# Optimization experiments

Measured on AMD Instinct MI355X. Metric: run time of the kernel, lower is better.

The kernel has to match this reference:

```python
"""Hybrid decoder trunk: DEPTH layers, each with three parallel causal token mixers and a dense SwiGLU channel mixer.

Per layer:
  h = RMSNorm(x); one combined input projection h @ w_in gives the columns of all mixers plus three branch gates.
  A: multi-scale causal mean pooling (windows 2/4/8/16 over four channel groups) minus the token, per-group linear map, per-channel scale.
  B: stick-breaking attention (no softmax, no positions, strictly causal), swept in 128-query blocks.
  C: HGRN2 gated linear recurrence with state expansion (chunkwise scan), per-layer forget lower bound, head RMSNorm and swish output gate.
  Each branch is projected to D_MODEL, merged by per-channel sigmoid gates, then one output projection and a residual add.
  Then RMSNorm + SwiGLU FFN + residual, then a per-layer input embedding p[i] projected to D_MODEL, gated by sigmoid(RMSNorm(x) @ W) and added.
Final RMSNorm.

Inputs:  x (BATCH, SEQ, D_MODEL) float32, p (DEPTH, BATCH, SEQ, 256) float32, stacked per-layer weights.
Output:  (BATCH, SEQ, D_MODEL).
"""
import jax, jax.numpy as jnp
from jax import lax
import numpy as np

D_MODEL = 2048
BATCH = 4
SEQ = 2048
DEPTH = 2

POOL_WIDTH = D_MODEL // 4
POOL_WINDOWS = (2, 4, 8, 16)
POOL_GROUPS = len(POOL_WINDOWS)
POOL_GROUP_DIM = POOL_WIDTH // POOL_GROUPS
SB_HEAD_DIM = 128
SB_WIDTH = D_MODEL // 2
SB_HEADS = SB_WIDTH // SB_HEAD_DIM
Q_BLOCK = 128
HG_HEAD_DIM = 128
HG_WIDTH = D_MODEL // 4
HG_HEADS = HG_WIDTH // HG_HEAD_DIM
HG_CHUNK = 64
LB_FLOOR = 1e-20
N_BRANCH = 3
D_FF = -(-8 * D_MODEL // (3 * 256)) * 256
PLE_DIM = 256
EPS = 1e-6

IN_SPLITS = (POOL_WIDTH, SB_WIDTH, SB_WIDTH, SB_WIDTH,
             HG_WIDTH, HG_WIDTH, HG_WIDTH, HG_WIDTH, N_BRANCH * D_MODEL)
IN_COLS = sum(IN_SPLITS)


def rms_norm(x, g):
    xf = x.astype(jnp.float32)
    y = xf * lax.rsqrt(jnp.mean(xf * xf, axis=-1, keepdims=True) + EPS)
    return (y * g.astype(jnp.float32)).astype(x.dtype)


def pool_mixer(u, w_group, scale):
    """u (B,S,POOL_WIDTH) -> (B,S,POOL_WIDTH). Trailing-window means via cumulative sums."""
    B, S, _ = u.shape
    ug = u.reshape(B, S, POOL_GROUPS, POOL_GROUP_DIM).astype(jnp.float32)
    c = jnp.cumsum(ug, axis=1)
    pos = jnp.arange(S)
    means = []
    for gi, w in enumerate(POOL_WINDOWS):
        cp = jnp.pad(c[:, :, gi], ((0, 0), (w, 0), (0, 0)))
        win_sum = cp[:, w:w + S] - cp[:, :S]
        cnt = jnp.minimum(pos + 1, w).astype(jnp.float32)
        means.append(win_sum / cnt[None, :, None])
    mean = jnp.stack(means, axis=2)
    mixed = (mean - ug).astype(u.dtype)
    y = jnp.einsum('bsgc,gcd->bsgd', mixed, w_group)
    return y.reshape(B, S, POOL_WIDTH) * scale


def stick_breaking_attention(q, k, v):
    """q,k,v (B,H,S,Dh). A[t,s] = beta_ts * prod_{s<j<t}(1-beta_tj), s<t, beta = sigmoid(q.k/sqrt(d))."""
    S = q.shape[2]
    scale = SB_HEAD_DIM ** -0.5
    outs = []
    for blk in range(S // Q_BLOCK):
        q0 = blk * Q_BLOCK
        kend = q0 + Q_BLOCK
        qb = q[:, :, q0:kend]
        kb = k[:, :, :kend]
        vb = v[:, :, :kend]
        z = jnp.einsum('bhtd,bhsd->bhts', qb, kb).astype(jnp.float32) * scale
        tpos = q0 + jnp.arange(Q_BLOCK)
        spos = jnp.arange(kend)
        mask = spos[None, :] < tpos[:, None]
        log_1mb = jnp.where(mask, jax.nn.log_sigmoid(-z), 0.0)
        later = lax.cumsum(log_1mb, axis=3, reverse=True) - log_1mb
        a = jnp.where(mask, jnp.exp(jax.nn.log_sigmoid(z) + later), 0.0)
        outs.append(jnp.einsum('bhts,bhsd->bhtd', a.astype(v.dtype), vb))
    return jnp.concatenate(outs, axis=2)


def hgrn2_recurrence(q, k, v, log_f):
    """S_t = diag(f_t) S_{t-1} + k_t v_t^T (k = 1-f), o_t = S_t^T q_t. Inputs (B,H,S,D) float32."""
    B, H, S, Dk = q.shape
    Dv = v.shape[-1]
    n = S // HG_CHUNK

    def to_chunks(a):
        return a.reshape(B, H, n, HG_CHUNK, a.shape[-1]).transpose(2, 0, 1, 3, 4)

    qc, kc, vc, fc = to_chunks(q), to_chunks(k), to_chunks(v), to_chunks(log_f)
    causal = jnp.tril(jnp.ones((HG_CHUNK, HG_CHUNK), dtype=bool))[:, :, None]

    def step(state, inp):
        qi, ki, vi, fi = inp
        b = jnp.cumsum(fi, axis=2)
        o_inter = jnp.einsum('bhtk,bhkv->bhtv', qi * jnp.exp(b), state)
        diff = b[:, :, :, None, :] - b[:, :, None, :, :]
        decay = jnp.where(causal, jnp.exp(jnp.minimum(diff, 0.0)), 0.0)
        scores = jnp.einsum('bhtk,bhsk,bhtsk->bhts', qi, ki, decay)
        o_intra = jnp.einsum('bhts,bhsv->bhtv', scores, vi)
        b_last = b[:, :, -1:, :]
        k_dec = ki * jnp.exp(b_last - b)
        new_state = state * jnp.exp(b_last[:, :, 0, :, None]) + jnp.einsum('bhsk,bhsv->bhkv', k_dec, vi)
        return new_state, o_inter + o_intra

    state0 = jnp.zeros((B, H, Dk, Dv), jnp.float32)
    _, ys = lax.scan(step, state0, (qc, kc, vc, fc))
    return ys.transpose(1, 2, 0, 3, 4).reshape(B, H, S, Dv)


def setup_inputs(seed: int = 0) -> dict:
    key = jax.random.key(seed)
    ks = jax.random.split(key, 20)
    f32 = jnp.float32

    def dense(k, shape, fan_in):
        return jax.random.normal(k, shape, f32) * (fan_in ** -0.5)

    def gain(k, shape):
        return 1.0 + 0.02 * jax.random.normal(k, shape, f32)

    return {
        "x": jax.random.normal(ks[0], (BATCH, SEQ, D_MODEL), f32),
        "p": jax.random.normal(ks[1], (DEPTH, BATCH, SEQ, PLE_DIM), f32),
        "norm_mix": gain(ks[2], (DEPTH, D_MODEL)),
        "w_in": dense(ks[3], (DEPTH, D_MODEL, IN_COLS), D_MODEL),
        "pool_w": dense(ks[4], (DEPTH, POOL_GROUPS, POOL_GROUP_DIM, POOL_GROUP_DIM), POOL_GROUP_DIM),
        "pool_scale": gain(ks[5], (DEPTH, POOL_WIDTH)),
        "hg_lb": 0.1 * jax.random.normal(ks[6], (DEPTH, HG_WIDTH), f32),
        "hg_norm": gain(ks[7], (DEPTH, HG_WIDTH)),
        "w_br_pool": dense(ks[8], (DEPTH, POOL_WIDTH, D_MODEL), POOL_WIDTH),
        "w_br_sb": dense(ks[9], (DEPTH, SB_WIDTH, D_MODEL), SB_WIDTH),
        "w_br_hg": dense(ks[10], (DEPTH, HG_WIDTH, D_MODEL), HG_WIDTH),
        "w_out": dense(ks[11], (DEPTH, D_MODEL, D_MODEL), D_MODEL),
        "norm_ffn": gain(ks[12], (DEPTH, D_MODEL)),
        "w_gate_up": dense(ks[13], (DEPTH, D_MODEL, 2 * D_FF), D_MODEL),
        "w_down": dense(ks[14], (DEPTH, D_FF, D_MODEL), D_FF),
        "norm_ple": gain(ks[15], (DEPTH, D_MODEL)),
        "w_ple_gate": dense(ks[16], (DEPTH, D_MODEL, D_MODEL), D_MODEL),
        "w_ple_proj": dense(ks[17], (DEPTH, PLE_DIM, D_MODEL), PLE_DIM),
        "norm_final": gain(ks[18], (D_MODEL,)),
    }


def reference(x, p, norm_mix, w_in, pool_w, pool_scale, hg_lb, hg_norm, w_br_pool, w_br_sb, w_br_hg,
              w_out, norm_ffn, w_gate_up, w_down, norm_ple, w_ple_gate, w_ple_proj, norm_final):
    B, S, _ = x.shape
    split_points = [int(c) for c in np.cumsum(IN_SPLITS)[:-1]]

    def heads(t, n):
        return t.reshape(B, S, n, -1).transpose(0, 2, 1, 3)

    def merge(t):
        return t.transpose(0, 2, 1, 3).reshape(B, S, -1)

    lb_sm = jax.nn.softmax(hg_lb.astype(jnp.float32), axis=0)
    lower_bounds = jnp.cumsum(lb_sm, axis=0) - lb_sm[0:1]

    for i in range(DEPTH):
        h = rms_norm(x, norm_mix[i])
        proj = h @ w_in[i]
        u_pool, sq, sk, sv, zf, hv, hq, og, gl = jnp.split(proj, split_points, axis=-1)

        y_pool = pool_mixer(u_pool, pool_w[i], pool_scale[i])

        y_sb = merge(stick_breaking_attention(heads(sq, SB_HEADS), heads(sk, SB_HEADS), heads(sv, SB_HEADS)))

        lb = jnp.clip(lower_bounds[i], 0.0, 1.0)
        zf32 = zf.astype(jnp.float32)
        log_f = jnp.logaddexp(jnp.log(jnp.maximum(lb, LB_FLOOR)),
                              jnp.log1p(-jnp.minimum(lb, 1.0 - 1e-6)) + jax.nn.log_sigmoid(zf32))
        k_in = (1.0 - lb) * jax.nn.sigmoid(-zf32)
        q_hg = jax.nn.silu(hq.astype(jnp.float32))
        o = hgrn2_recurrence(heads(q_hg, HG_HEADS), heads(k_in, HG_HEADS),
                             heads(hv.astype(jnp.float32), HG_HEADS), heads(log_f, HG_HEADS))
        o = o * lax.rsqrt(jnp.mean(o * o, axis=-1, keepdims=True) + EPS)
        y_hg = (merge(o) * hg_norm[i].astype(jnp.float32) * jax.nn.silu(og.astype(jnp.float32))).astype(x.dtype)

        gates = jax.nn.sigmoid(gl).reshape(B, S, N_BRANCH, D_MODEL)
        mixed = (gates[:, :, 0] * (y_pool @ w_br_pool[i])
                 + gates[:, :, 1] * (y_sb @ w_br_sb[i])
                 + gates[:, :, 2] * (y_hg @ w_br_hg[i]))
        x = x + mixed @ w_out[i]

        h = rms_norm(x, norm_ffn[i])
        g_ff, u_ff = jnp.split(h @ w_gate_up[i], 2, axis=-1)
        x = x + (jax.nn.silu(g_ff) * u_ff) @ w_down[i]

        ple_gate = jax.nn.sigmoid(rms_norm(x, norm_ple[i]) @ w_ple_gate[i])
        x = x + ple_gate * (p[i] @ w_ple_proj[i])

    return rms_norm(x, norm_final)
```

## Files before the change

kernel.hip:

```cpp
#include <hip/hip_runtime.h>
#include <hip/hip_cooperative_groups.h>
#include <cstdio>
#include <cstdint>
namespace cg = cooperative_groups;

#ifndef PHMASK
#define PHMASK 0xFFFF
#endif
#ifndef REP_MASK
#define REP_MASK 0
#endif
#ifndef EXTRA_SYNCS
#define EXTRA_SYNCS 0
#endif
#ifndef CHAIN_TWICE
#define CHAIN_TWICE 0
#endif
#ifndef MK_MULTI
#define MK_MULTI 0
#endif

typedef unsigned short bf16_t;
typedef short bf16x8 __attribute__((ext_vector_type(8)));
typedef short s16x4 __attribute__((ext_vector_type(4)));
// ... 338 lines not shown
};

constexpr int LDS_MISC = 131072, LDS_PSUM = 132096, LDS_BYTES = 132096 + 4096;
constexpr int PPL = 8;
constexpr int NPHASE = 2 + PPL * NLAYER;

struct Args { const float* in[19]; float* out; unsigned char* ws; int ph_lo, ph_hi; };

__device__ __forceinline__ float wave_sum(float v, int lane) {
#pragma unroll
    for (int o = 1; o < 64; o <<= 1) v += shflx(v, o, lane);
    return v;
}
template <bool F32OUT>
__device__ __forceinline__ void rmsnorm_rows(const float* X, const float* G, bf16_t* OB, float* OF) {
    const int tid_ = opaque_tid(); const int lane = tid_ & 63, gw = blockIdx.x * 8 + (tid_ >> 6), ngw = gridDim.x * 8;
    for (int row = gw; row < TT; row += ngw) {
        const f32x4* xr = (const f32x4*)(X + (size_t)row * DM) + lane;
        f32x4 v[8]; float s = 0.f;
#pragma unroll
        for (int j = 0; j < 8; ++j) { v[j] = xr[64 * j]; s += (v[j][0] * v[j][0] + v[j][1] * v[j][1]) + (v[j][2] * v[j][2] + v[j][3] * v[j][3]); }
        const float rstd = 1.0f / sqrtf(wave_sum(s, lane) * (1.0f / DM) + EPS);
#pragma unroll
        for (int j = 0; j < 8; ++j) { const f32x4 gg = ((const f32x4*)G)[lane + 64 * j]; const f32x4 y = v[j] * rstd * gg;
            if (F32OUT) ((f32x4*)(OF + (size_t)row * DM))[lane + 64 * j] = y;
            else { u32x2 w; w.x = cvt_pk_bf16(y[0], y[1]); w.y = cvt_pk_bf16(y[2], y[3]); ((u32x2*)(OB + (size_t)row * DM))[lane + 64 * j] = w; } }
    }
}

__device__ __forceinline__ void final_norm_rows(const bf16_t* XB, const float* SS, const float* G, float* OF) {
    const int tid_ = opaque_tid(); const int lane = tid_ & 63, gw = blockIdx.x * 8 + (tid_ >> 6), ngw = gridDim.x * 8;
    for (int row = gw; row < TT; row += ngw) {
        const float rstd = rstd_row(SS, row);
#pragma unroll
        for (int j = 0; j < 4; ++j) { const u32x4 w = ((const u32x4*)(XB + (size_t)row * DM))[lane + 64 * j];
            const f32x4 ga = ((const f32x4*)G)[2 * (lane + 64 * j)], gb = ((const f32x4*)G)[2 * (lane + 64 * j) + 1];
            f32x4 y0, y1; y0[0] = bflo(w.x) * rstd * ga[0]; y0[1] = bfhi(w.x) * rstd * ga[1]; y0[2] = bflo(w.y) * rstd * ga[2]; y0[3] = bfhi(w.y) * rstd * ga[3];
            y1[0] = bflo(w.z) * rstd * gb[0]; y1[1] = bfhi(w.z) * rstd * gb[1]; y1[2] = bflo(w.w) * rstd * gb[2]; y1[3] = bfhi(w.w) * rstd * gb[3];
            ((f32x4*)(OF + (size_t)row * DM))[2 * (lane + 64 * j)] = y0; ((f32x4*)(OF + (size_t)row * DM))[2 * (lane + 64 * j) + 1] = y1; }
    }
}
__device__ __forceinline__ void rows_bf16_ss(const float* X, bf16_t* OB, float* SSO) {
    const int tid_ = opaque_tid(); const int lane = tid_ & 63, gw = blockIdx.x * 8 + (tid_ >> 6), ngw = gridDim.x * 8;
    for (int row = gw; row < TT; row += ngw) {
        const f32x4* xr = (const f32x4*)(X + (size_t)row * DM) + lane; float s = 0.f;
#pragma unroll
        for (int j = 0; j < 8; ++j) { const f32x4 v = xr[64 * j]; s += (v[0] * v[0] + v[1] * v[1]) + (v[2] * v[2] + v[3] * v[3]);
            u32x2 w; w.x = cvt_pk_bf16(v[0], v[1]); w.y = cvt_pk_bf16(v[2], v[3]); ((u32x2*)(OB + (size_t)row * DM))[lane + 64 * j] = w; }
        s = wave_sum(s, lane); if (lane == 0) { float z = 0.f; asm volatile("" : "+v"(z)); *(f32x4*)(SSO + (size_t)row * 8) = (f32x4){s, z, z, z}; *(f32x4*)(SSO + (size_t)row * 8 + 4) = (f32x4){z, z, z, z}; }
    }
}
struct TJob { const float* src; const float* gain; bf16_t* dst; int N, ldd, k0, n0, drow0, dk0; };
__device__ __forceinline__ TJob tjob_decode(const Args& a, int it) {
    constexpr int C_IN = 16 * 92, C_BP = 4 * 16, C_BS = 8 * 16, C_BH = 4 * 16, C_OUT = 256, C_GU = 16 * 88, C_DN = 44 * 16, C_PG = 256, C_PP = 2 * 16;
    constexpr int PER_L = C_IN + C_BP + C_BS + C_BH + C_OUT + C_GU + C_DN + C_PG + C_PP;
    const int L = it / PER_L; int r = it - L * PER_L;
    unsigned char* wl = a.ws + WS_W0 + (size_t)L * WL_SIZE;
    TJob J; J.gain = nullptr; J.dk0 = 0; int nkb, gu = 0;
    if (r < C_IN) { J.src = a.in[3] + (size_t)L * DM * INC; J.N = INC; J.dst = (bf16_t*)(wl + WL_IN); J.ldd = DM; nkb = 16; J.gain = a.in[2] + (size_t)L * DM; }
    else if ((r -= C_IN) < C_BP) { J.src = a.in[8] + (size_t)L * 512 * DM; J.N = DM; J.dst = (bf16_t*)(wl + WL_BR); J.ldd = DM; nkb = 4; }
    else if ((r -= C_BP) < C_BS) { J.src = a.in[9] + (size_t)L * 1024 * DM; J.N = DM; J.dst = (bf16_t*)(wl + WL_BR); J.ldd = DM; J.dk0 = 512; nkb = 8; }
    else if ((r -= C_BS) < C_BH) { J.src = a.in[10] + (size_t)L * 512 * DM; J.N = DM; J.dst = (bf16_t*)(wl + WL_BR); J.ldd = DM; J.dk0 = 1536; nkb = 4; }
    else if ((r -= C_BH) < C_OUT) { J.src = a.in[11] + (size_t)L * DM * DM; J.N = DM; J.dst = (bf16_t*)(wl + WL_OUT); J.ldd = DM; nkb = 16; }
    else if ((r -= C_OUT) < C_GU) { J.src = a.in[13] + (size_t)L * DM * 2 * DFF; J.N = 2 * DFF; J.dst = (bf16_t*)(wl + WL_GU); J.ldd = DM; nkb = 16; gu = 1; J.gain = a.in[12] + (size_t)L * DM; }
    else if ((r -= C_GU) < C_DN) { J.src = a.in[14] + (size_t)L * DFF * DM; J.N = DM; J.dst = (bf16_t*)(wl + WL_DN); J.ldd = DFF; nkb = 44; }
    else if ((r -= C_DN) < C_PG) { J.src = a.in[16] + (size_t)L * DM * DM; J.N = DM; J.dst = (bf16_t*)(wl + WL_PG); J.ldd = DM; nkb = 16; J.gain = a.in[15] + (size_t)L * DM; }
    else { r -= C_PG; J.src = a.in[17] + (size_t)L * PLE * DM; J.N = DM; J.dst = (bf16_t*)(wl + WL_PP); J.ldd = PLE; nkb = 2; }
    const int nb = r / nkb, kb = r - nb * nkb;
    J.drow0 = nb * 128; if (gu) J.drow0 = nb < 44 ? 256 * nb : 256 * (nb - 44) + 128;
    J.k0 = kb * 128; J.n0 = nb * 128;
    return J;
}
__device__ __forceinline__ void tjob_load(const TJob& J, int tid, f32x4 (&v)[8]) {
#pragma unroll
    for (int p = 0; p < 8; ++p) { const int k = p * 16 + (tid >> 5), c = (tid & 31) * 4;
        v[p] = __builtin_nontemporal_load((const f32x4*)(J.src + (size_t)(J.k0 + k) * J.N + J.n0 + c)); if (J.gain) v[p] = v[p] * J.gain[J.k0 + k]; }
}
__device__ __forceinline__ void tjob_finish(const TJob& J, int tid, const f32x4 (&v)[8], float* sm) {
#pragma unroll
    for (int p = 0; p < 8; ++p) { const int k = p * 16 + (tid >> 5), c = (tid & 31) * 4; float* s = sm + k * 129 + c; s[0] = v[p][0]; s[1] = v[p][1]; s[2] = v[p][2]; s[3] = v[p][3]; }
    __syncthreads();
#pragma unroll
    for (int i = 0; i < 4; ++i) { const int item = tid + 512 * i, c = item & 15, n = item >> 4; const float* s = sm + (8 * c) * 129 + n;
        u32x4 w; w.x = cvt_pk_bf16(s[0], s[129]); w.y = cvt_pk_bf16(s[2 * 129], s[3 * 129]); w.z = cvt_pk_bf16(s[4 * 129], s[5 * 129]); w.w = cvt_pk_bf16(s[6 * 129], s[7 * 129]);
        *(u32x4*)(J.dst + (size_t)(J.drow0 + n) * J.ldd + J.dk0 + J.k0 + 8 * c) = w; }
    __syncthreads();
}

__device__ __forceinline__ void prologue_phase(const Args& a, unsigned char* lds) {
    float* sm = (float*)lds;
    constexpr int N_ITEMS = NLAYER * (16 * 92 + 4 * 16 + 8 * 16 + 4 * 16 + 256 + 16 * 88 + 44 * 16 + 256 + 2 * 16);
    {   const int tid = opaque_tid();
        int it = blockIdx.x;
        if (it < N_ITEMS) {
            TJob J = tjob_decode(a, it); f32x4 v[8]; tjob_load(J, tid, v);
            for (;;) {
                const int itn = it + gridDim.x; const bool more = itn < N_ITEMS;
                TJob Jn = J; f32x4 vn[8];
#pragma unroll
                for (int p = 0; p < 8; ++p) vn[p] = v[p];
                if (more) { Jn = tjob_decode(a, itn); tjob_load(Jn, tid, vn); }
                tjob_finish(J, tid, v, sm);
                if (!more) break;
                J = Jn; it = itn;
#pragma unroll
                for (int p = 0; p < 8; ++p) v[p] = vn[p];
            }
        }
    }
    { const f32x4* ps = (const f32x4*)a.in[1]; u32x2* pd = (u32x2*)(a.ws + WS_PB); const int n4 = NLAYER * TT * PLE / 4;
      for (int i = blockIdx.x * 512 + opaque_tid(); i < n4; i += gridDim.x * 512) { const f32x4 v = ps[i]; u32x2 w; w.x = cvt_pk_bf16(v[0], v[1]); w.y = cvt_pk_bf16(v[2], v[3]); pd[i] = w; } }
    rows_bf16_ss(a.in[0], (bf16_t*)(a.ws + WS_H), (float*)(a.ws + WS_X));
}

__device__ __forceinline__ void pool_unit(unsigned char* lds, int tile, int gi, int L, const Args& a) {
    float* Wl = (float*)lds; float* uw = Wl + 128 * 128; float* mx = uw + 47 * 128;
    const int tid = opaque_tid();
    const float* U = (const float*)(a.ws + WS_U);
    const float* PW = a.in[4] + ((size_t)L * 4 + gi) * 128 * 128;
    const int t0 = tile * 32, s0 = t0 & (SEQ - 1);
#pragma unroll
    for (int i = 0; i < 8; ++i) ((f32x4*)Wl)[tid + 512 * i] = ((const f32x4*)PW)[tid + 512 * i];
    for (int i = tid; i < 47 * 32; i += 512) { const int rr = i >> 5, c4 = i & 31; const int sp = s0 - 15 + rr;
        f32x4 v = (f32x4){0.f, 0.f, 0.f, 0.f};
        if (sp >= 0) v = *(const f32x4*)(U + (size_t)(t0 - 15 + rr) * 512 + gi * 128 + c4 * 4);
        ((f32x4*)uw)[i] = v; }
    __syncthreads();
    const int w = 2 << gi;
    for (int i = tid; i < 32 * 128; i += 512) { const int tt = i >> 7, c = i & 127; float s = 0.f;
        for (int j = 0; j < w; ++j) s += uw[(15 + tt - j) * 128 + c];
        const int cnt = min(s0 + tt + 1, w);
        mx[i] = s / (float)cnt - uw[(15 + tt) * 128 + c]; }
    __syncthreads();
    const int d = tid & 127, tg = tid >> 7;
    float acc[8];
#pragma unroll
    for (int j = 0; j < 8; ++j) acc[j] = 0.f;
    for (int c = 0; c < 128; c += 4) {
        const float w0 = Wl[c * 128 + d], w1 = Wl[(c + 1) * 128 + d], w2 = Wl[(c + 2) * 128 + d], w3 = Wl[(c + 3) * 128 + d];
#pragma unroll
        for (int j = 0; j < 8; ++j) { const f32x4 mv = *(const f32x4*)(mx + (tg * 8 + j) * 128 + c); acc[j] += mv[0] * w0 + mv[1] * w1 + mv[2] * w2 + mv[3] * w3; }
    }
    const float sc = a.in[5][(size_t)L * 512 + gi * 128 + d];
    bf16_t* Y = (bf16_t*)(a.ws + WS_Y);
#pragma unroll
    for (int j = 0; j < 8; ++j) Y[(size_t)(t0 + tg * 8 + j) * 2048 + gi * 128 + d] = (bf16_t)(cvt_pk_bf16(acc[j] * sc, 0.f) & 0xffff);
    __syncthreads();
}

__device__ __forceinline__ void attn_unit(unsigned char* lds, int b, int h, int qb, const Args& a) {
    const bf16_t* SQ = (const bf16_t*)(a.ws + WS_SQ); const bf16_t* SK = (const bf16_t*)(a.ws + WS_SK); const bf16_t* VT = (const bf16_t*)(a.ws + WS_VT);
    bf16_t* Y = (bf16_t*)(a.ws + WS_Y);
    const int tid = opaque_tid(), lane = tid & 63, wid = tid >> 6, r = lane & 31, hi = lane >> 5;
    const int half = wid >> 2, wq = wid & 3, t256 = tid & 255;
    const int q0 = qb * 128, qw0 = q0 + wq * 32;
    const size_t rowbase = (size_t)b * SEQ;
    constexpr int KBY = 64 * 272, VBY = 128 * 144, BUF = KBY + VBY;
    unsigned char* hb = lds + half * BUF;
    bf16x8 qf[8];
    { const bf16_t* qp = SQ + (rowbase + qw0 + r) * 1024 + h * 128 + hi * 8;
#pragma unroll
      for (int ds = 0; ds < 8; ++ds) qf[ds] = *(const bf16x8*)(qp + ds * 16); }
    f32x16 o[4];
#pragma unroll
    for (int i = 0; i < 4; ++i)
#pragma unroll
        for (int j = 0; j < 16; ++j) o[i][j] = 0.f;
    float R = 1.f;
    const int nst = qb + 1;
    const int jstart = half == 0 ? 2 * qb + 1 : qb;
    u32x4 st[8];
#define ATT_LOAD(jj) do { _Pragma("unroll") for (int i = 0; i < 4; ++i) { const int ch = t256 + 256 * i; \
        st[i] = *(const u32x4*)(SK + (rowbase + 64 * (jj) + (ch >> 4)) * 1024 + h * 128 + (ch & 15) * 8); \
        st[4 + i] = *(const u32x4*)(VT + (((size_t)(b * 8 + h) * 128 + (ch >> 3)) << 11) + 64 * (jj) + (ch & 7) * 8); } } while (0)
#define ATT_STORE() do { _Pragma("unroll") for (int i = 0; i < 4; ++i) { const int ch = t256 + 256 * i; \
        *(u32x4*)(hb + (ch >> 4) * 272 + (ch & 15) * 16) = st[i]; *(u32x4*)(hb + KBY + (ch >> 3) * 144 + (ch & 7) * 16) = st[4 + i]; } } while (0)
    ATT_LOAD(jstart); ATT_STORE();
    __syncthreads();
    for (int sidx = 0; sidx < nst; ++sidx) {
        const int j = jstart - sidx;
        if (sidx + 1 < nst) ATT_LOAD(j - 1);
        if (64 * j <= qw0 + 31) {
            const unsigned char* Kb = hb; const unsigned char* Vb = hb + KBY;
            f32x16 p[2];
#pragma unroll
            for (int hh = 0; hh < 2; ++hh) {
#pragma unroll
                for (int jj = 0; jj < 16; ++jj) p[hh][jj] = 0.f;
#pragma unroll
                for (int ds = 0; ds < 8; ++ds) { const bf16x8 ka = *(const bf16x8*)(Kb + (32 * hh + r) * 272 + (16 * ds + 8 * hi) * 2); p[hh] = MFMA32(ka, qf[ds], p[hh]); }
            }
            const int t = qw0 + r; const int sbase = 64 * j + 4 * hi;
            float G[8];
#define ATT_ELEM(MASKED) \
            _Pragma("unroll") for (int hh = 0; hh < 2; ++hh) \
                _Pragma("unroll") for (int g = 0; g < 4; ++g) { \
                    float mm[4], bb[4]; \
                    _Pragma("unroll") for (int i = 0; i < 4; ++i) { const float uu = __builtin_amdgcn_exp2f(p[hh][4 * g + i]); \
                        const float mi = __builtin_amdgcn_rcpf(1.0f + uu); \
                        if (MASKED) { const int s = sbase + 32 * hh + 8 * g + i; const bool valid = s < t; mm[i] = valid ? mi : 1.0f; bb[i] = valid ? 1.0f - mi : 0.0f; } \
                        else { mm[i] = mi; bb[i] = 1.0f - mi; } } \
                    const float e2 = mm[3], e1 = mm[2] * e2, e0 = mm[1] * e1; \
                    G[hh * 4 + g] = mm[0] * e0; \
                    p[hh][4 * g + 0] = bb[0] * e0; p[hh][4 * g + 1] = bb[1] * e1; p[hh][4 * g + 2] = bb[2] * e2; p[hh][4 * g + 3] = bb[3]; \
                }
            if (64 * j + 63 < qw0) { ATT_ELEM(false) } else { ATT_ELEM(true) }
#undef ATT_ELEM
            float X = 1.0f;
#pragma unroll
            for (int idx = 7; idx >= 0; --idx) { const float gp = shflx(G[idx], 32, lane); const float f = X * (hi == 0 ? gp : 1.0f) * R;
                const int hh = idx >> 2, g = idx & 3;
#pragma unroll
                for (int i = 0; i < 4; ++i) p[hh][4 * g + i] *= f;
                X *= G[idx] * gp; }
            R *= X;
            bf16x8 pa[4];
#pragma unroll
            for (int kb = 0; kb < 4; ++kb) { const int hh = kb >> 1, b8 = (kb & 1) * 8;
                pa[kb] = pack8(p[hh][b8], p[hh][b8 + 1], p[hh][b8 + 2], p[hh][b8 + 3], p[hh][b8 + 4], p[hh][b8 + 5], p[hh][b8 + 6], p[hh][b8 + 7]); }
#pragma unroll
            for (int kb = 0; kb < 4; ++kb)
#pragma unroll
                for (int db = 0; db < 4; ++db) { const unsigned char* vp = Vb + (32 * db + r) * 144 + (16 * kb + 4 * hi) * 2;
                    const s16x4 lo = *(const s16x4*)vp, hi4 = *(const s16x4*)(vp + 16);
                    const bf16x8 vf = (bf16x8){lo[0], lo[1], lo[2], lo[3], hi4[0], hi4[1], hi4[2], hi4[3]};
                    o[db] = MFMA32(pa[kb], vf, o[db]); }
        }
        __syncthreads();
        if (sidx + 1 < nst) ATT_STORE();
        __syncthreads();
    }
#undef ATT_LOAD
#undef ATT_STORE
    float* OF = (float*)lds; float* RB = (float*)(lds + 128 * 132 * 4);
    if (half == 1) {
#pragma unroll
        for (int db = 0; db < 4; ++db)
#pragma unroll
            for (int reg = 0; reg < 16; ++reg) OF[(32 * wq + crow(reg, hi)) * 132 + 32 * db + r] = o[db][reg];
    } else if (hi == 0) RB[32 * wq + r] = R;
    __syncthreads();
    if (half == 0) {
#pragma unroll
        for (int reg = 0; reg < 16; ++reg) { const int q = 32 * wq + crow(reg, hi); const float rr = RB[q];
#pragma unroll
            for (int db = 0; db < 4; ++db) { const float v = o[db][reg] + rr * OF[q * 132 + 32 * db + r];
                Y[(rowbase + q0 + q) * 2048 + 512 + h * 128 + 32 * db + r] = (bf16_t)(cvt_pk_bf16(v, 0.f) & 0xffff); } }
    }
    __syncthreads();
}

__device__ __forceinline__ void hgrn_prep_unit(unsigned char* lds, int bh, int c, int L, const Args& a) {
    const float* ZF = (const float*)(a.ws + WS_ZF); const float* HQ = (const float*)(a.ws + WS_HQ); const bf16_t* HV = (const bf16_t*)(a.ws + WS_HV);
    bf16_t* HQD = (bf16_t*)(a.ws + WS_HQD); bf16_t* HKD = (bf16_t*)(a.ws + WS_HKD); bf16_t* HVT = (bf16_t*)(a.ws + WS_HVT);
    float* HDEC = (float*)(a.ws + WS_HDEC); float* HOI = (float*)(a.ws + WS_HOI);
    const int b = bh >> 2, h = bh & 3;
    const int tid = opaque_tid(), lane = tid & 63, wid = tid >> 6, r = lane & 31, hi = lane >> 5;
    float* TOT = (float*)lds; unsigned char* QD = lds + 2048; unsigned char* KT = QD + 32 * 272; unsigned char* VTl = KT + 32 * 272;
    const int k = tid & 127, tq = tid >> 7;
    float lbA, lbB, oml;
    { const int ch = h * 128 + k; const float h0 = a.in[6][ch], h1 = a.in[6][512 + ch]; const float mxv = fmaxf(h0, h1);
      const float e0 = __expf(h0 - mxv), e1 = __expf(h1 - mxv); float lb = (L == 0) ? 0.f : e1 / (e0 + e1);
      lb = fminf(fmaxf(lb, 0.f), 1.f); lbA = fmaxf(lb, 1e-20f); lbB = 1.0f - fminf(lb, 1.0f - 1e-6f); oml = 1.0f - lb; }
    const size_t row0 = (size_t)b * SEQ + c * 32;
    const size_t gbase = (row0 + tq * 8) * 512 + h * 128 + k;
    const size_t fidx = (size_t)(bh * 64 + c) * 4096 + (size_t)((((k >> 5) * 2 + (tq >> 1)) * 64 + (tq & 1) * 32 + (k & 31)) * 8);
    float kk[8], bl[8], qv[8]; float bs = 0.f;
#pragma unroll
    for (int i = 0; i < 8; ++i) { float zf = ZF[gbase + (size_t)i * 512]; qv[i] = HQ[gbase + (size_t)i * 512];
        zf = fminf(fmaxf(zf, -80.f), 80.f); const float e = __expf(-zf); const float sg = __builtin_amdgcn_rcpf(1.0f + e);
        const float f = lbA + lbB * sg; bs += logf(f); bl[i] = bs; kk[i] = oml * e * sg; }
    TOT[tq * 128 + k] = bs;
    { unsigned short x[8];
#pragma unroll
      for (int i = 0; i < 8; ++i) x[i] = HV[gbase + (size_t)i * 512];
      u32x4 w; w.x = x[0] | ((unsigned)x[1] << 16); w.y = x[2] | ((unsigned)x[3] << 16); w.z = x[4] | ((unsigned)x[5] << 16); w.w = x[6] | ((unsigned)x[7] << 16);
      *(u32x4*)(VTl + k * 80 + tq * 16) = w; *(u32x4*)(HVT + fidx) = w; }
    __syncthreads();
    float off = 0.f, tot = 0.f;
#pragma unroll
    for (int q = 0; q < 4; ++q) { const float v = TOT[q * 128 + k]; tot += v; if (q < tq) off += v; }
    float kd[8];
#pragma unroll
    for (int i = 0; i < 8; ++i) { const float bt = off + bl[i]; const int t = tq * 8 + i;
        *(bf16_t*)(QD + t * 272 + k * 2) = (bf16_t)(cvt_pk_bf16(qv[i] * __expf(bt), 0.f) & 0xffff);
        *(bf16_t*)(KT + t * 272 + k * 2) = (bf16_t)(cvt_pk_bf16(kk[i] * __expf(fminf(-bt, 80.f)), 0.f) & 0xffff);
        kd[i] = kk[i] * __expf(tot - bt); }
    *(bf16x8*)(HKD + fidx) = pack8(kd[0], kd[1], kd[2], kd[3], kd[4], kd[5], kd[6], kd[7]);
    if (tq == 0) HDEC[(size_t)(bh * 64 + c) * 128 + k] = __expf(tot);
    __syncthreads();
    { const int k0 = 32 * (wid >> 1) + 16 * (wid & 1) + 4 * hi; const unsigned char* p = QD + r * 272 + k0 * 2;
      const s16x4 lo = *(const s16x4*)p, hi4 = *(const s16x4*)(p + 16);
      *(bf16x8*)(HQD + (size_t)(bh * 64 + c) * 4096 + (wid * 64 + lane) * 8) = (bf16x8){lo[0], lo[1], lo[2], lo[3], hi4[0], hi4[1], hi4[2], hi4[3]}; }
    if (wid < 4) {
        const int w = wid;
        f32x16 pt;
#pragma unroll
        for (int j = 0; j < 16; ++j) pt[j] = 0.f;
#pragma unroll
        for (int ks = 0; ks < 8; ++ks) { const bf16x8 ka = *(const bf16x8*)(KT + r * 272 + (16 * ks + 8 * hi) * 2); const bf16x8 qa = *(const bf16x8*)(QD + r * 272 + (16 * ks + 8 * hi) * 2);
            pt = MFMA32(ka, qa, pt); }
#pragma unroll
        for (int reg = 0; reg < 16; ++reg) { if (crow(reg, hi) > r) pt[reg] = 0.f; }
        const bf16x8 pa0 = pack8(pt[0], pt[1], pt[2], pt[3], pt[4], pt[5], pt[6], pt[7]);
        const bf16x8 pa1 = pack8(pt[8], pt[9], pt[10], pt[11], pt[12], pt[13], pt[14], pt[15]);
        f32x16 o;
#pragma unroll
        for (int j = 0; j < 16; ++j) o[j] = 0.f;
#pragma unroll
        for (int s16 = 0; s16 < 2; ++s16) { const unsigned char* vp = VTl + (32 * w + r) * 80 + (16 * s16 + 4 * hi) * 2;
            const s16x4 lo = *(const s16x4*)vp, hi4 = *(const s16x4*)(vp + 16);
            const bf16x8 vf = (bf16x8){lo[0], lo[1], lo[2], lo[3], hi4[0], hi4[1], hi4[2], hi4[3]};
            o = MFMA32(s16 ? pa1 : pa0, vf, o); }
#pragma unroll
        for (int reg = 0; reg < 16; ++reg) HOI[(row0 + crow(reg, hi)) * 512 + h * 128 + 32 * w + r] = o[reg];
    }
    __syncthreads();
}

__device__ __forceinline__ float dpp_sum16(float v) {
    v += __int_as_float(__builtin_amdgcn_update_dpp(0, __float_as_int(v), 0xB1, 0xF, 0xF, true));
    v += __int_as_float(__builtin_amdgcn_update_dpp(0, __float_as_int(v), 0x4E, 0xF, 0xF, true));
    v += __int_as_float(__builtin_amdgcn_update_dpp(0, __float_as_int(v), 0x141, 0xF, 0xF, true));
    v += __int_as_float(__builtin_amdgcn_update_dpp(0, __float_as_int(v), 0x140, 0xF, 0xF, true));
    return v;
}
__device__ __forceinline__ void hgrn_chain_unit(unsigned char* lds, int bh, int L, const Args& a) {
    const bf16_t* HQD = (const bf16_t*)(a.ws + WS_HQD); const bf16_t* HKD = (const bf16_t*)(a.ws + WS_HKD); const bf16_t* HVT = (const bf16_t*)(a.ws + WS_HVT);
    const float* HDEC = (const float*)(a.ws + WS_HDEC); const float* HOI = (const float*)(a.ws + WS_HOI);
    const bf16_t* OG = (const bf16_t*)(a.ws + WS_OG); bf16_t* Y = (bf16_t*)(a.ws + WS_Y);
    const int b = bh >> 2, h = bh & 3;
    const int tid = opaque_tid(), lane = tid & 63, wid = tid >> 6, r = lane & 31, hi = lane >> 5;
    constexpr int BUFB = 25088;
    float* OB = (float*)(lds + 3 * BUFB);
    f32x16 Sacc[4];
#pragma unroll
    for (int i = 0; i < 4; ++i)
#pragma unroll
        for (int j = 0; j < 16; ++j) Sacc[i][j] = 0.f;
    const size_t cb = (size_t)bh * 64;
    const size_t rowb = (size_t)b * SEQ;
    u32x4 stA[3], stB[3]; f32x4 sdA = (f32x4){0.f, 0.f, 0.f, 0.f}, sdB = sdA;
#define HG_LOAD(cc, st, sd) do { const int cc_ = (cc) < 63 ? (cc) : 63; const size_t e_ = (cb + cc_) * 4096 + (size_t)tid * 8; st[0] = *(const u32x4*)(HQD + e_); st[1] = *(const u32x4*)(HKD + e_); st[2] = *(const u32x4*)(HVT + e_); \
        sd = *(const f32x4*)(HDEC + (cb + cc_) * 128 + (tid & 31) * 4); } while (0)
#define HG_STORE(bi, st, sd) do { unsigned char* B_ = lds + (bi) * BUFB; *(u32x4*)(B_ + tid * 16) = st[0]; *(u32x4*)(B_ + 8192 + tid * 16) = st[1]; *(u32x4*)(B_ + 16384 + tid * 16) = st[2]; \
        if (tid < 32) *(f32x4*)(B_ + 24576 + tid * 16) = sd; } while (0)
    HG_LOAD(0, stA, sdA); HG_STORE(0, stA, sdA); HG_LOAD(1, stA, sdA); HG_STORE(1, stA, sdA);
    HG_LOAD(2, stB, sdB);
    const int pt_ = tid >> 4, seg = tid & 15; const int ch = h * 128 + seg * 8;
    const float* gn = a.in[7] + (size_t)L * 512 + ch; const f32x4 g0 = *(const f32x4*)gn, g1 = *(const f32x4*)(gn + 4);
    f32x4 oiA0, oiA1, oiB0, oiB1; u32x4 ogA, ogB;
#define HG_PLOAD(cc, o0, o1, og_) do { const int cp_ = (cc) < 63 ? (cc) : 63; const size_t row_ = rowb + cp_ * 32 + pt_; o0 = *(const f32x4*)(HOI + row_ * 512 + ch); o1 = *(const f32x4*)(HOI + row_ * 512 + ch + 4); og_ = *(const u32x4*)(OG + row_ * 512 + ch); } while (0)
    HG_PLOAD(0, oiA0, oiA1, ogA);
    __syncthreads();
#define HG_ITER(c, stX, sdX, stY, sdY, oiC0, oiC1, ogC, oiN0, oiN1, ogN) do { \
        const int bi = (c) % 3; \
        HG_LOAD((c) + 3, stX, sdX); \
        HG_PLOAD((c) + 1, oiN0, oiN1, ogN); \
        if (wid < 4) { \
            const int w = wid; const unsigned char* B = lds + bi * BUFB; \
            f32x16 o, o2; \
            _Pragma("unroll") for (int j = 0; j < 16; ++j) { o[j] = 0.f; o2[j] = 0.f; } \
            _Pragma("unroll") for (int kb = 0; kb < 4; ++kb) \
                _Pragma("unroll") for (int s16 = 0; s16 < 2; ++s16) { const bf16x8 aq = *(const bf16x8*)(B + ((kb * 2 + s16) * 64 + lane) * 16); const int b8 = 8 * s16; \
                    const bf16x8 bsv = pack8(Sacc[kb][b8], Sacc[kb][b8 + 1], Sacc[kb][b8 + 2], Sacc[kb][b8 + 3], Sacc[kb][b8 + 4], Sacc[kb][b8 + 5], Sacc[kb][b8 + 6], Sacc[kb][b8 + 7]); \
                    if (kb < 2) o = MFMA32(aq, bsv, o); else o2 = MFMA32(aq, bsv, o2); } \
            _Pragma("unroll") for (int kb = 0; kb < 4; ++kb) { \
                _Pragma("unroll") for (int g = 0; g < 4; ++g) { const f32x4 dd = *(const f32x4*)(B + 24576 + (32 * kb + 8 * g + 4 * hi) * 4); \
                    _Pragma("unroll") for (int i = 0; i < 4; ++i) Sacc[kb][4 * g + i] *= dd[i]; } \
                _Pragma("unroll") for (int s16 = 0; s16 < 2; ++s16) { const bf16x8 ka = *(const bf16x8*)(B + 8192 + ((kb * 2 + s16) * 64 + lane) * 16); \
                    const bf16x8 va = *(const bf16x8*)(B + 16384 + ((w * 2 + s16) * 64 + lane) * 16); \
                    Sacc[kb] = MFMA32(ka, va, Sacc[kb]); } \
            } \
            _Pragma("unroll") for (int reg = 0; reg < 16; ++reg) OB[crow(reg, hi) * 132 + 32 * w + r] = o[reg] + o2[reg]; \
        } \
        __syncthreads(); \
        { const size_t row = rowb + (c) * 32 + pt_; const float* op = OB + pt_ * 132 + seg * 8; \
          const f32x4 x0 = *(const f32x4*)op + oiC0, x1 = *(const f32x4*)(op + 4) + oiC1; \
          float ss = (x0[0] * x0[0] + x0[1] * x0[1]) + (x0[2] * x0[2] + x0[3] * x0[3]) + (x1[0] * x1[0] + x1[1] * x1[1]) + (x1[2] * x1[2] + x1[3] * x1[3]); \
          ss = dpp_sum16(ss); \
          const float rstd = __builtin_amdgcn_rsqf(ss * (1.0f / 128.0f) + EPS); \
          f32x4 y0, y1; \
          y0[0] = x0[0] * rstd * g0[0] * bflo(ogC.x); y0[1] = x0[1] * rstd * g0[1] * bfhi(ogC.x); y0[2] = x0[2] * rstd * g0[2] * bflo(ogC.y); y0[3] = x0[3] * rstd * g0[3] * bfhi(ogC.y); \
          y1[0] = x1[0] * rstd * g1[0] * bflo(ogC.z); y1[1] = x1[1] * rstd * g1[1] * bfhi(ogC.z); y1[2] = x1[2] * rstd * g1[2] * bflo(ogC.w); y1[3] = x1[3] * rstd * g1[3] * bfhi(ogC.w); \
          *(u32x4*)(Y + row * 2048 + 1536 + ch) = pack8v(y0, y1); } \
        HG_STORE(((c) + 2) % 3, stY, sdY); \
        __syncthreads(); \
    } while (0)
    for (int c = 0; c < 64; c += 2) {
        HG_ITER(c, stA, sdA, stB, sdB, oiA0, oiA1, ogA, oiB0, oiB1, ogB);
        HG_ITER(c + 1, stB, sdB, stA, sdA, oiB0, oiB1, ogB, oiA0, oiA1, ogA);
    }
#undef HG_ITER
#undef HG_PLOAD
#undef HG_LOAD
#undef HG_STORE
}

#define WQ_NEXT(cw) ({ if (threadIdx.x == 0) sh[0] = atomicAdd((cw), 1u); __syncthreads(); const int u_ = (int)sh[0]; __syncthreads(); u_; })
constexpr int INP_MAIN_COLT = 40;
__device__ __forceinline__ void mixer_phase(const Args& a, unsigned char* lds, int L, int mp, int rep) {
    unsigned* ctr = (unsigned*)(a.ws + WS_CTL) + 64 * (L * 4 + mp * 2 + rep);
    volatile unsigned* sh = (volatile unsigned*)(lds + LDS_MISC);
    if (mp == 0) {
        for (;;) { const int u = WQ_NEXT(ctr); if (u >= 2048) break;
            if (u < 1024) hgrn_prep_unit(lds, u >> 6, u & 63, L, a);
            else { const int x = u - 1024; pool_unit(lds, x >> 2, x & 3, L, a); } }
    } else {
        { const int u = WQ_NEXT(ctr); if (u < 16) { hgrn_chain_unit(lds, u, L, a); if (CHAIN_TWICE) { __syncthreads(); hgrn_chain_unit(lds, u, L, a); } } }
        for (;;) { const int x = WQ_NEXT(ctr + 8); if (x >= 32 * (46 - INP_MAIN_COLT)) break;
            pg8::Gemm g{(const bf16_t*)(a.ws + WS_H), (const bf16_t*)(a.ws + WS_W0 + (size_t)L * WL_SIZE + WL_IN), TT, INC, DM, DM, 1, 0, 0, 0, DM / 64, 0, 0};
            pg8::OneUnit S1{x / (46 - INP_MAIN_COLT), INP_MAIN_COLT + x % (46 - INP_MAIN_COLT)};
            EpiIn E{a.ws, 3 * L * TT};
            pg8::gemm_phase((PG8_LAS unsigned char*)lds, g, S1, E); }
        for (;;) { const int x = WQ_NEXT(ctr + 16); if (x >= 512) break;
            attn_unit(lds, (x & 31) >> 3, x & 7, 15 - (x >> 5), a); }
    }
}
__device__ __forceinline__ void pp_queue(const Args& a, unsigned char* lds, int L) {
    unsigned* ctr = (unsigned*)(a.ws + WS_CTL) + 64 * (L * 4 + 2) + 24;
    volatile unsigned* sh = (volatile unsigned*)(lds + LDS_MISC);
    for (;;) { const int x = WQ_NEXT(ctr); if (x >= 256) break;
        pg8::Gemm g{(const bf16_t*)(a.ws + WS_PB) + (size_t)L * TT * PLE, (const bf16_t*)(a.ws + WS_W0 + (size_t)L * WL_SIZE + WL_PP), TT, DM, PLE, PLE, 1, 0, 0, 0, PLE / 64, 0, 0};
        pg8::OneUnit S1{x >> 3, x & 7};
        EpiBf16 E{a.ws};
        pg8::gemm_phase((PG8_LAS unsigned char*)lds, g, S1, E); }
}

#define LAS __attribute__((address_space(3)))
#define XB_TMO      128
#define XB_XCNT(j)  (256  + 64 * (j))
#define XB_XSUB(j)  (1280 + 64 * (j))
#define XB_XGEN(j)  (2304 + 64 * (j))
#define XB_TOP      3328
#define XB_TOPGEN   3392
#define XCD_BAR_WORDS 3456
#define XB_SPIN_CAP (1u << 20)
__device__ __forceinline__ unsigned xb_ld(unsigned* p)              { return __hip_atomic_load(p, __ATOMIC_RELAXED, __HIP_MEMORY_SCOPE_AGENT); }
__device__ __forceinline__ unsigned xb_add(unsigned* p, unsigned v) { return __hip_atomic_fetch_add(p, v, __ATOMIC_RELAXED, __HIP_MEMORY_SCOPE_AGENT); }
__device__ __forceinline__ unsigned xb_xcc_id() { return (unsigned)__builtin_amdgcn_s_getreg((3 << 11) | 20) & 0xFu; }
#define XB_SPIN(cond, bar) do { unsigned _sp = 0; while (cond) { __builtin_amdgcn_s_sleep(1); \
    if ((++_sp & 255u) == 0u) { if (xb_ld(&(bar)[XB_TMO])) break; if (_sp > XB_SPIN_CAP) { atomicAdd(&(bar)[XB_TMO], 1u); break; } } } } while (0)
struct XcdBarrier { unsigned* bar; unsigned x; volatile LAS unsigned* st; };
__device__ __forceinline__ XcdBarrier xcd_barrier_post(unsigned* bar, volatile LAS unsigned* st) {
    XcdBarrier b; b.bar = bar; b.x = xb_xcc_id(); b.st = st;
    if (threadIdx.x == 0) (void)xb_add(&bar[XB_XCNT(b.x)], 1u);
    return b;
}
__device__ __forceinline__ void xcd_barrier_complete(unsigned* bar, unsigned x, unsigned& nloc, unsigned& nx) {
    const unsigned G = gridDim.x * gridDim.y * gridDim.z;
    unsigned sum, cnt, mine, sp = 0u;
    for (;;) {
        sum = 0u; cnt = 0u; mine = 0u;
#pragma nounroll
        for (unsigned j = 0; j < 16; ++j) { const unsigned c = xb_ld(&bar[XB_XCNT(j)]); sum += c; cnt += (c > 0u) ? 1u : 0u; mine = (j == x) ? c : mine; }
        if (sum == G) break;
        __builtin_amdgcn_s_sleep(1);
        if ((++sp & 255u) == 0u) { if (xb_ld(&bar[XB_TMO])) break; if (sp > XB_SPIN_CAP) { atomicAdd(&bar[XB_TMO], 1u); break; } }
    }
    nloc = mine > 0u ? mine : 1u; nx = cnt > 0u ? cnt : 1u;
}
__device__ __forceinline__ void xcd_barrier(const XcdBarrier& b) {
    asm volatile("s_waitcnt vmcnt(0)" ::: "memory");
    __syncthreads();
    if (threadIdx.x == 0) {
        unsigned* bar = b.bar; asm volatile("" : "+s"(bar));
        __builtin_amdgcn_s_waitcnt(0);
        unsigned nloc = b.st[0], nx = b.st[1];
        if (nloc == 0u) { xcd_barrier_complete(bar, b.x, nloc, nx); b.st[0] = nloc; b.st[1] = nx; }
        const unsigned old = xb_add(&bar[XB_XSUB(b.x)], 1u);
        const unsigned gen = old / nloc;
        if (old + 1u == (gen + 1u) * nloc) {
            __builtin_amdgcn_fence(__ATOMIC_RELEASE, "agent");
            asm volatile("s_waitcnt vmcnt(0)" ::: "memory");
            const unsigned og = xb_add(&bar[XB_TOP], 1u);
            const unsigned tg = og / nx;
            if (og + 1u == (tg + 1u) * nx) xb_add(&bar[XB_TOPGEN], 1u);
            else XB_SPIN(xb_ld(&bar[XB_TOPGEN]) == tg, bar);
            __builtin_amdgcn_fence(__ATOMIC_ACQUIRE, "agent");
            xb_add(&bar[XB_XGEN(b.x)], 1u);
            asm volatile("s_waitcnt vmcnt(0)" ::: "memory");
        } else {
            XB_SPIN(xb_ld(&bar[XB_XGEN(b.x)]) == gen, bar);
            __builtin_amdgcn_fence(__ATOMIC_ACQUIRE, "agent");
            asm volatile("s_waitcnt vmcnt(0)" ::: "memory");
        }
    }
    __syncthreads();
}

typedef const Args __attribute__((address_space(4)))* KArgP;
#define LOAD_ARGS KArgP ap = (KArgP)__builtin_amdgcn_kernarg_segment_ptr(); asm volatile("" : "+s"(ap)); Args A; \
    _Pragma("unroll") for (int i_ = 0; i_ < 19; ++i_) A.in[i_] = ap->in[i_]; A.out = ap->out; A.ws = ap->ws; A.ph_lo = 0; A.ph_hi = 0;
__global__ void __launch_bounds__(512, 2) mega(Args a) {
    extern __shared__ __attribute__((aligned(16))) unsigned char lds[];
    cg::grid_group grid = cg::this_grid();
    PG8_LAS unsigned char* lds3 = (PG8_LAS unsigned char*)lds;
    const int G = gridDim.x, bx = blockIdx.x;
    if (threadIdx.x == 0) { ((volatile LAS unsigned*)((LAS unsigned char*)lds + LDS_MISC))[8] = 0u; ((volatile LAS unsigned*)((LAS unsigned char*)lds + LDS_MISC))[9] = 0u; }
    __syncthreads();
    XcdBarrier xbar = xcd_barrier_post((unsigned*)(a.ws + WS_CTL) + 1024, (volatile LAS unsigned*)((LAS unsigned char*)lds + LDS_MISC) + 8);
    constexpr int ph_hi_ = NPHASE;
#pragma nounroll
    for (int ph = 0; ph < ph_hi_; ++ph) {
      const int nrep = 1 + ((ph == 0 ? (REP_MASK >> 15) : (ph == NPHASE - 1 ? 0 : (REP_MASK >> ((ph - 1) % PPL)))) & 1);
      for (int rep = 0; rep < nrep; ++rep) {
        if (ph == 0) { if (PHMASK & 0x8000) { LOAD_ARGS prologue_phase(A, lds); } }
        else if (ph == NPHASE - 1) { if (PHMASK & 0x4000) { LOAD_ARGS final_norm_rows((const bf16_t*)(A.ws + WS_H), (const float*)(A.ws + WS_X) + (size_t)(3 * NLAYER) * TT * 8, A.in[18], A.out); } }
        else {
            const int L = (ph - 1) / PPL, s = (ph - 1) % PPL;
            if (s == 0) { if (PHMASK & (1 << 0)) {
                LOAD_ARGS unsigned char* wl = A.ws + WS_W0 + (size_t)L * WL_SIZE;
                pg8::Gemm g{(const bf16_t*)(A.ws + WS_H), (const bf16_t*)(wl + WL_IN), TT, INC, DM, DM, 1, 0, 0, 0, DM / 64, 0, 0};
                pg8::StaticOrder S; S.init(TT, INP_MAIN_COLT * 256, G, bx, 1);
                EpiIn E{A.ws, 3 * L * TT};
                pg8::gemm_phase(lds3, g, S, E);
            }} else if (s == 1) { if (PHMASK & (1 << 1)) {
                LOAD_ARGS mixer_phase(A, lds, L, 0, rep);
            }} else if (s == 2) { if (PHMASK & (1 << 2)) {
                LOAD_ARGS mixer_phase(A, lds, L, 1, rep);
            }} else if (s == 3) { if (PHMASK & (1 << 3)) {
                LOAD_ARGS unsigned char* wl = A.ws + WS_W0 + (size_t)L * WL_SIZE;
                pg8::Gemm g{(const bf16_t*)(A.ws + WS_Y), (const bf16_t*)(wl + WL_BR), TT, DM, DM, DM, 3, 0, 512, 1536, 8, 16, 8};
                pg8::StaticOrder S; S.init(TT, DM, G, bx, 3);
                EpiBranch E{A.ws};
                pg8::gemm_phase(lds3, g, S, E);
            }} else if (s == 4) { if (PHMASK & (1 << 4)) {
                LOAD_ARGS unsigned char* wl = A.ws + WS_W0 + (size_t)L * WL_SIZE;
                pg8::Gemm g{(const bf16_t*)(A.ws + WS_MIX), (const bf16_t*)(wl + WL_OUT), TT, DM, DM, DM, 1, 0, 0, 0, DM / 64, 0, 0};
                pg8::StaticOrder S; S.init(TT, DM, G, bx, 1);
                EpiResid E{A.ws, 0, 0, (3 * L + 1) * TT};
                pg8::gemm_phase(lds3, g, S, E);
            }} else if (s == 5) { if (PHMASK & (1 << 5)) {
                LOAD_ARGS unsigned char* wl = A.ws + WS_W0 + (size_t)L * WL_SIZE;
                pg8::Gemm g{(const bf16_t*)(A.ws + WS_H), (const bf16_t*)(wl + WL_GU), TT, 2 * DFF, DM, DM, 1, 0, 0, 0, DM / 64, 0, 0};
                pg8::StaticOrder S; S.init(TT, 2 * DFF, G, bx, 1);
                EpiSwiglu E{A.ws, (3 * L + 1) * TT};
                pg8::gemm_phase(lds3, g, S, E);
                if (rep == 0) pp_queue(A, lds, L);
            }} else if (s == 6) { if (PHMASK & (1 << 6)) {
                LOAD_ARGS unsigned char* wl = A.ws + WS_W0 + (size_t)L * WL_SIZE;
                pg8::Gemm g{(const bf16_t*)(A.ws + WS_ACT), (const bf16_t*)(wl + WL_DN), TT, DM, DFF, DFF, 1, 0, 0, 0, DFF / 64, 0, 0};
                pg8::StaticOrder S; S.init(TT, DM, G, bx, 1);
                EpiResid E{A.ws, 0, (int)(WS_HB - WS_H), (3 * L + 2) * TT};
                pg8::gemm_phase(lds3, g, S, E);
            }} else { if (PHMASK & (1 << 7)) {
                LOAD_ARGS unsigned char* wl = A.ws + WS_W0 + (size_t)L * WL_SIZE;
                pg8::Gemm g{(const bf16_t*)(A.ws + WS_HB), (const bf16_t*)(wl + WL_PG), TT, DM, DM, DM, 1, 0, 0, 0, DM / 64, 0, 0};
                pg8::StaticOrder S; S.init(TT, DM, G, bx, 1);
                EpiPle E{A.ws, (3 * L + 2) * TT};
                pg8::gemm_phase(lds3, g, S, E);
            }}
        }
        if (ph + 1 < ph_hi_ || rep + 1 < nrep) { if (ph == 0) grid.sync(); else xcd_barrier(xbar); }
      }
    }
    for (int i = 0; i < EXTRA_SYNCS; ++i) xcd_barrier(xbar);
}

extern "C" void kernel_launch(void* const* d_in, const int* in_sizes, int n_in, void* d_out, int out_size, void* d_ws, size_t ws_size, hipStream_t stream) {
    static int grid = 0;
    if (grid == 0) {
        if (n_in != 19 || out_size != TT * DM || ws_size < WS_END) { fprintf(stderr, "kernel_launch: unexpected problem (n_in %d out %d ws %zu need %zu)\n", n_in, out_size, ws_size, (size_t)WS_END); grid = -1; return; }
        int dev = 0, cus = 0, per_cu = 0;
        hipGetDevice(&dev); hipDeviceGetAttribute(&cus, hipDeviceAttributeMultiprocessorCount, dev);
        if (hipFuncSetAttribute((const void*)mega, hipFuncAttributeMaxDynamicSharedMemorySize, LDS_BYTES) != hipSuccess) { fprintf(stderr, "kernel_launch: hipFuncSetAttribute failed\n"); grid = -1; return; }
        if (hipOccupancyMaxActiveBlocksPerMultiprocessor(&per_cu, (const void*)mega, 512, LDS_BYTES) != hipSuccess || per_cu < 1) { fprintf(stderr, "kernel_launch: occupancy query gave %d\n", per_cu); per_cu = 1; }
        (void)hipGetLastError();
        grid = cus * per_cu;
// ... 17 lines not shown
```

Measured before the change: 2.723 ms.

## Restructure stick-breaking attention into 256-query units with early exit on vanished weights

Each attention work unit now covers 256 queries with eight warps, each owning 32 queries, and walks key blocks backward with a shared double buffer. This replaces the old split-KV scheme, where two halves processed separate key ranges and were merged through LDS. After every key block the workgroup publishes a per-warp ballot of whether the remaining stick-breaking product R is exactly zero, and stops once every warp reports zero. This skips the far-past key blocks whose contribution has underflowed. The change also lowers the input-GEMM column split handed to this phase (INP_MAIN_COLT 40→32). Costs: half as many attention units, so less parallelism, and the early exit only helps when R actually underflows to zero, which depends on the data.

```diff
diff --git a/kernel.hip b/kernel.hip
--- a/kernel.hip
+++ b/kernel.hip
@@ -514,11 +514,10 @@
     const bf16_t* SQ = (const bf16_t*)(a.ws + WS_SQ); const bf16_t* SK = (const bf16_t*)(a.ws + WS_SK); const bf16_t* VT = (const bf16_t*)(a.ws + WS_VT);
     bf16_t* Y = (bf16_t*)(a.ws + WS_Y);
     const int tid = opaque_tid(), lane = tid & 63, wid = tid >> 6, r = lane & 31, hi = lane >> 5;
-    const int half = wid >> 2, wq = wid & 3, t256 = tid & 255;
-    const int q0 = qb * 128, qw0 = q0 + wq * 32;
+    const int q0 = qb * 256, qw0 = q0 + wid * 32;
     const size_t rowbase = (size_t)b * SEQ;
     constexpr int KBY = 64 * 272, VBY = 128 * 144, BUF = KBY + VBY;
-    unsigned char* hb = lds + half * BUF;
+    volatile unsigned* FLG = (volatile unsigned*)(lds + 2 * BUF);
     bf16x8 qf[8];
     { const bf16_t* qp = SQ + (rowbase + qw0 + r) * 1024 + h * 128 + hi * 8;
 #pragma unroll
@@ -529,21 +528,20 @@
 #pragma unroll
         for (int j = 0; j < 16; ++j) o[i][j] = 0.f;
     float R = 1.f;
-    const int nst = qb + 1;
-    const int jstart = half == 0 ? 2 * qb + 1 : qb;
-    u32x4 st[8];
-#define ATT_LOAD(jj) do { _Pragma("unroll") for (int i = 0; i < 4; ++i) { const int ch = t256 + 256 * i; \
+    const int jmax = qb * 4 + 3;
+    u32x4 st[4];
+#define ATT_LOAD(jj) do { _Pragma("unroll") for (int i = 0; i < 2; ++i) { const int ch = tid + 512 * i; \
         st[i] = *(const u32x4*)(SK + (rowbase + 64 * (jj) + (ch >> 4)) * 1024 + h * 128 + (ch & 15) * 8); \
-        st[4 + i] = *(const u32x4*)(VT + (((size_t)(b * 8 + h) * 128 + (ch >> 3)) << 11) + 64 * (jj) + (ch & 7) * 8); } } while (0)
-#define ATT_STORE() do { _Pragma("unroll") for (int i = 0; i < 4; ++i) { const int ch = t256 + 256 * i; \
-        *(u32x4*)(hb + (ch >> 4) * 272 + (ch & 15) * 16) = st[i]; *(u32x4*)(hb + KBY + (ch >> 3) * 144 + (ch & 7) * 16) = st[4 + i]; } } while (0)
-    ATT_LOAD(jstart); ATT_STORE();
-    __syncthreads();
-    for (int sidx = 0; sidx < nst; ++sidx) {
-        const int j = jstart - sidx;
-        if (sidx + 1 < nst) ATT_LOAD(j - 1);
+        st[2 + i] = *(const u32x4*)(VT + (((size_t)(b * 8 + h) * 128 + (ch >> 3)) << 11) + 64 * (jj) + (ch & 7) * 8); } } while (0)
+#define ATT_STORE(bufp) do { _Pragma("unroll") for (int i = 0; i < 2; ++i) { const int ch = tid + 512 * i; \
+        *(u32x4*)((bufp) + (ch >> 4) * 272 + (ch & 15) * 16) = st[i]; *(u32x4*)((bufp) + KBY + (ch >> 3) * 144 + (ch & 7) * 16) = st[2 + i]; } } while (0)
+    ATT_LOAD(jmax); ATT_STORE(lds);
+    __syncthreads();
+    for (int j = jmax; j >= 0; --j) {
+        const int cur = (jmax - j) & 1;
+        if (j > 0) ATT_LOAD(j - 1);
         if (64 * j <= qw0 + 31) {
-            const unsigned char* Kb = hb; const unsigned char* Vb = hb + KBY;
+            const unsigned char* Kb = lds + cur * BUF; const unsigned char* Vb = Kb + KBY;
             f32x16 p[2];
 #pragma unroll
             for (int hh = 0; hh < 2; ++hh) {
@@ -588,27 +586,22 @@
                     const bf16x8 vf = (bf16x8){lo[0], lo[1], lo[2], lo[3], hi4[0], hi4[1], hi4[2], hi4[3]};
                     o[db] = MFMA32(pa[kb], vf, o[db]); }
         }
+        { const bool wdone = __builtin_amdgcn_ballot_w64(R != 0.0f) == 0ull;
+          if (lane == 0) FLG[cur * 8 + wid] = wdone ? 1u : 0u; }
+        if (j > 0) ATT_STORE(lds + (cur ^ 1) * BUF);
         __syncthreads();
-        if (sidx + 1 < nst) ATT_STORE();
-        __syncthreads();
+        unsigned alld = 1u;
+#pragma unroll
+        for (int w = 0; w < 8; ++w) alld &= FLG[cur * 8 + w];
+        if (alld) break;
     }
 #undef ATT_LOAD
 #undef ATT_STORE
-    float* OF = (float*)lds; float* RB = (float*)(lds + 128 * 132 * 4);
-    if (half == 1) {
-#pragma unroll
-        for (int db = 0; db < 4; ++db)
-#pragma unroll
-            for (int reg = 0; reg < 16; ++reg) OF[(32 * wq + crow(reg, hi)) * 132 + 32 * db + r] = o[db][reg];
-    } else if (hi == 0) RB[32 * wq + r] = R;
-    __syncthreads();
-    if (half == 0) {
-#pragma unroll
-        for (int reg = 0; reg < 16; ++reg) { const int q = 32 * wq + crow(reg, hi); const float rr = RB[q];
-#pragma unroll
-            for (int db = 0; db < 4; ++db) { const float v = o[db][reg] + rr * OF[q * 132 + 32 * db + r];
-                Y[(rowbase + q0 + q) * 2048 + 512 + h * 128 + 32 * db + r] = (bf16_t)(cvt_pk_bf16(v, 0.f) & 0xffff); } }
-    }
+#pragma unroll
+    for (int db = 0; db < 4; ++db)
+#pragma unroll
+        for (int reg = 0; reg < 16; ++reg)
+            Y[(rowbase + qw0 + crow(reg, hi)) * 2048 + 512 + h * 128 + 32 * db + r] = (bf16_t)(cvt_pk_bf16(o[db][reg], 0.f) & 0xffff);
     __syncthreads();
 }
 
@@ -760,7 +753,7 @@
 }
 
 #define WQ_NEXT(cw) ({ if (threadIdx.x == 0) sh[0] = atomicAdd((cw), 1u); __syncthreads(); const int u_ = (int)sh[0]; __syncthreads(); u_; })
-constexpr int INP_MAIN_COLT = 40;
+constexpr int INP_MAIN_COLT = 32;
 __device__ __forceinline__ void mixer_phase(const Args& a, unsigned char* lds, int L, int mp, int rep) {
     unsigned* ctr = (unsigned*)(a.ws + WS_CTL) + 64 * (L * 4 + mp * 2 + rep);
     volatile unsigned* sh = (volatile unsigned*)(lds + LDS_MISC);
@@ -775,8 +768,8 @@
             pg8::OneUnit S1{x / (46 - INP_MAIN_COLT), INP_MAIN_COLT + x % (46 - INP_MAIN_COLT)};
             EpiIn E{a.ws, 3 * L * TT};
             pg8::gemm_phase((PG8_LAS unsigned char*)lds, g, S1, E); }
-        for (;;) { const int x = WQ_NEXT(ctr + 16); if (x >= 512) break;
-            attn_unit(lds, (x & 31) >> 3, x & 7, 15 - (x >> 5), a); }
+        for (;;) { const int x = WQ_NEXT(ctr + 16); if (x >= 256) break;
+            attn_unit(lds, (x & 31) >> 3, x & 7, 7 - (x >> 5), a); }
     }
 }
 __device__ __forceinline__ void pp_queue(const Args& a, unsigned char* lds, int L) {
```

New measurement: 2.627 ms. -3.5%, faster.
